# Kernel tuning notes

Hardware: AMD Instinct MI355X
Metric: run time of the kernel (lower is better)

The kernel has to match this reference:

```python
import math
import jax, jax.numpy as jnp
from jax import lax


D_MODEL = 2048
BATCH = 4
SEQ = 4096
DEPTH = 2

MEM_LEN = 256
RWKV_WIDTH = D_MODEL // 2
RWKV_HEAD = 64
RWKV_HEADS = RWKV_WIDTH // RWKV_HEAD
DECAY_LORA = 64
AAA_LORA = 64
GATE_LORA = 160
RWKV_COLS = 3 * RWKV_WIDTH + DECAY_LORA + AAA_LORA + GATE_LORA
DIFF_WIDTH = D_MODEL - RWKV_WIDTH
DIFF_VHEAD = 128
DIFF_HEADS = DIFF_WIDTH // DIFF_VHEAD
DIFF_QK = DIFF_VHEAD // 2
ROT_DIMS = DIFF_QK // 4
ROPE_THETA = 500000.0
N_IN = RWKV_COLS + 3 * DIFF_WIDTH
BLOCK_Q = 128
XATTN_HEADS = 4
XATTN_HEAD = 128
XATTN_WIDTH = XATTN_HEADS * XATTN_HEAD
PEER_HEADS = 8
PEER_KEYS = 128
PEER_EXPERTS = PEER_KEYS * PEER_KEYS
PEER_HALF = 128
PEER_TOPK = 16
PEER_CHUNK = 64
LN_EPS = 1e-5
GN_EPS = 64e-5
DEEPNORM_ALPHA = (2.0 * DEPTH) ** 0.25
DEEPNORM_BETA = (8.0 * DEPTH) ** -0.25


F32 = jnp.float32


def _f(t):
    return t.astype(F32)


def layer_norm(x, w, b):
    xf = _f(x)
    mu = xf.mean(-1, keepdims=True)
    var = jnp.mean(jnp.square(xf - mu), -1, keepdims=True)
    return ((xf - mu) * lax.rsqrt(var + LN_EPS) * _f(w) + _f(b)).astype(x.dtype)


def rwkv7_scan(r, w, k, v, a, b):
    def step(state, inp):
        r_t, w_t, k_t, v_t, a_t, b_t = inp
        sa = jnp.einsum('bhij,bhj->bhi', state, a_t)
        state = (state * w_t[:, :, None, :] + sa[..., None] * b_t[:, :, None, :]
                 + v_t[..., None] * k_t[:, :, None, :])
        y = jnp.einsum('bhij,bhj->bhi', state, r_t)
        return state, y
    B, S, H, N = r.shape
    xs = tuple(jnp.moveaxis(t, 1, 0) for t in (r, w, k, v, a, b))
    s0 = jnp.zeros((B, H, N, N), F32)
    _, ys = lax.scan(step, s0, xs)
    return jnp.moveaxis(ys, 0, 1)


def rwkv7_time_mix(p, shift_mu, w0, w_up, a0, a_up, g_up, k_k, k_a, r_k, lnx_w, lnx_b):
    B, S, _ = p.shape
    H, N, C = RWKV_HEADS, RWKV_HEAD, RWKV_WIDTH
    pf = _f(p)
    p_prev = jnp.pad(pf, ((0, 0), (1, 0), (0, 0)))[:, :-1]
    pf = pf + (p_prev - pf) * _f(shift_mu)
    r = pf[..., :C]
    k = pf[..., C:2 * C]
    v = pf[..., 2 * C:3 * C]
    o = 3 * C
    wd = pf[..., o:o + DECAY_LORA]
    o += DECAY_LORA
    ad = pf[..., o:o + AAA_LORA]
    o += AAA_LORA
    gd = pf[..., o:o + GATE_LORA]
    w_log = -jax.nn.softplus(-(_f(w0) + jnp.tanh(wd) @ _f(w_up))) - 0.5
    decay = jnp.exp(-jnp.exp(w_log))
    iclr = jax.nn.sigmoid(_f(a0) + ad @ _f(a_up))
    g = jax.nn.sigmoid(gd) @ _f(g_up)
    heads = lambda t: t.reshape(B, S, H, N)
    kk = heads(k * _f(k_k))
    kk = kk / jnp.maximum(jnp.linalg.norm(kk, axis=-1, keepdims=True), 1e-12)
    k = k * (1.0 + (iclr - 1.0) * _f(k_a))
    rh, kh, vh, ih = heads(r), heads(k), heads(v), heads(iclr)
    y = rwkv7_scan(rh, heads(decay), kh, vh, -kk, kk * ih)
    mu = y.mean(-1, keepdims=True)
    var = jnp.mean(jnp.square(y - mu), -1, keepdims=True)
    y = ((y - mu) * lax.rsqrt(var + GN_EPS)).reshape(B, S, C) * _f(lnx_w) + _f(lnx_b)
    bonus = jnp.sum(rh * kh * _f(r_k), -1, keepdims=True) * vh
    return (y + bonus.reshape(B, S, C)) * g


def partial_rope(t, cos, sin):
    half = ROT_DIMS // 2
    t1 = t[..., :half]
    t2 = t[..., half:ROT_DIMS]
    return jnp.concatenate([t1 * cos - t2 * sin, t2 * cos + t1 * sin, t[..., ROT_DIMS:]], -1)


def diff_attention(q, k, v, positions, lam_q1, lam_k1, lam_q2, lam_k2, subln_w, layer_idx):
    B, S, _ = q.shape
    H = DIFF_HEADS
    q = q.reshape(B, S, H, 2, DIFF_QK)
    k = k.reshape(B, S, H, 2, DIFF_QK)
    v = v.reshape(B, S, H, DIFF_VHEAD).transpose(0, 2, 1, 3)
    inv_freq = ROPE_THETA ** (-(jnp.arange(0, ROT_DIMS, 2, dtype=F32) / ROT_DIMS))
    ang = _f(positions)[..., None] * inv_freq
    cos = jnp.cos(ang)[:, :, None, None, :].astype(q.dtype)
    sin = jnp.sin(ang)[:, :, None, None, :].astype(q.dtype)
    q = partial_rope(q, cos, sin).transpose(0, 2, 3, 1, 4)
    k = partial_rope(k, cos, sin).transpose(0, 2, 3, 1, 4)
    lam_init = 0.8 - 0.6 * math.exp(-0.3 * layer_idx)
    lam = (jnp.exp(jnp.sum(_f(lam_q1) * _f(lam_k1))) - jnp.exp(jnp.sum(_f(lam_q2) * _f(lam_k2)))
           + lam_init)
    scale = DIFF_QK ** -0.5
    outs = []
    for i in range(S // BLOCK_Q):
        start, end = i * BLOCK_Q, (i + 1) * BLOCK_Q
        qb = q[:, :, :, start:end]
        kb = k[:, :, :, :end]
        vb = v[:, :, :end]
        s = jnp.einsum('bhcqd,bhckd->bhcqk', qb, kb, preferred_element_type=F32) * scale
        qpos = start + jnp.arange(BLOCK_Q)
        kpos = jnp.arange(end)
        s = jnp.where(kpos[None, :] <= qpos[:, None], s, -jnp.inf)
        pr = jax.nn.softmax(s, axis=-1)
        attn = pr[:, :, 0] - lam * pr[:, :, 1]
        outs.append(jnp.einsum('bhqk,bhkd->bhqd', attn.astype(vb.dtype), vb,
                               preferred_element_type=F32))
    o = jnp.concatenate(outs, axis=2)
    o = o * lax.rsqrt(jnp.mean(jnp.square(o), -1, keepdims=True) + LN_EPS) * _f(subln_w)
    o = o * (1.0 - lam_init)
    return o.transpose(0, 2, 1, 3).reshape(B, S, DIFF_WIDTH)


def memory_cross_attention(x, mem, wq, wk, wv, wo):
    B, S, _ = x.shape
    M = mem.shape[1]
    q = (x @ wq).reshape(B, S, XATTN_HEADS, XATTN_HEAD)
    k = (mem @ wk).reshape(B, M, XATTN_HEADS, XATTN_HEAD)
    v = (mem @ wv).reshape(B, M, XATTN_HEADS, XATTN_HEAD)
    s = jnp.einsum('bshd,bmhd->bhsm', q, k, preferred_element_type=F32) * (XATTN_HEAD ** -0.5)
    pr = jax.nn.softmax(s, axis=-1).astype(v.dtype)
    o = jnp.einsum('bhsm,bmhd->bshd', pr, v).reshape(B, S, XATTN_WIDTH)
    return o @ wo


def peer_ffn(x, pq, subkeys, peer_u, peer_v):
    B, S, D = x.shape
    T = B * S
    K = PEER_TOPK
    xt = x.reshape(T, D)
    q = (xt @ pq).reshape(T, PEER_HEADS, 2, PEER_HALF)
    s = jnp.einsum('thcd,ckd->thck', q, subkeys, preferred_element_type=F32)
    sv, si = lax.top_k(s, K)
    cand = (sv[:, :, 0, :, None] + sv[:, :, 1, None, :]).reshape(T, PEER_HEADS, K * K)
    fv, fi = lax.top_k(cand, K)
    i1 = jnp.take_along_axis(si[:, :, 0], fi // K, axis=-1)
    i2 = jnp.take_along_axis(si[:, :, 1], fi % K, axis=-1)
    experts = (i1 * PEER_KEYS + i2).reshape(T, PEER_HEADS * K)
    gates = jax.nn.softmax(fv, axis=-1).reshape(T, PEER_HEADS * K)
    n_chunks = T // PEER_CHUNK

    def chunk(args):
        xc, ec, gc = args
        hc = jnp.einsum('cd,ced->ce', xc, peer_u[ec], preferred_element_type=F32)
        ac = jax.nn.gelu(hc, approximate=False) * gc
        return jnp.einsum('ce,ced->cd', ac.astype(xc.dtype), peer_v[ec])

    y = lax.map(chunk, (xt.reshape(n_chunks, PEER_CHUNK, D),
                        experts.reshape(n_chunks, PEER_CHUNK, -1),
                        gates.reshape(n_chunks, PEER_CHUNK, -1)))
    return y.reshape(B, S, D).astype(x.dtype)


def setup_inputs(seed: int = 0) -> dict:
    key = jax.random.key(seed)
    ks = jax.random.split(key, 40)
    L = DEPTH
    nrm = lambda k, shape, sc: jax.random.normal(k, shape, F32) * sc
    gain = lambda k, shape: 1.0 + 0.05 * jax.random.normal(k, shape, F32)
    positions = (jnp.arange(SEQ, dtype=jnp.int32)[None, :]
                 + jax.random.randint(ks[2], (BATCH, 1), 0, 1024, dtype=jnp.int32))
    return {
        'x': nrm(ks[0], (BATCH, SEQ, D_MODEL), 1.0),
        'mem': nrm(ks[1], (BATCH, MEM_LEN, D_MODEL), 1.0),
        'positions': positions,
        'w_in': nrm(ks[3], (L, D_MODEL, N_IN), D_MODEL ** -0.5),
        'shift_mu': jax.random.uniform(ks[4], (L, RWKV_COLS), F32),
        'w0': jax.random.uniform(ks[5], (L, RWKV_WIDTH), F32, -6.0, 1.0),
        'w_up': nrm(ks[6], (L, DECAY_LORA, RWKV_WIDTH), 0.5 * DECAY_LORA ** -0.5),
        'a0': nrm(ks[7], (L, RWKV_WIDTH), 0.5),
        'a_up': nrm(ks[8], (L, AAA_LORA, RWKV_WIDTH), AAA_LORA ** -0.5),
        'g_up': nrm(ks[9], (L, GATE_LORA, RWKV_WIDTH), GATE_LORA ** -0.5),
        'k_k': 0.85 + 0.05 * jax.random.normal(ks[10], (L, RWKV_WIDTH), F32),
        'k_a': gain(ks[11], (L, RWKV_WIDTH)),
        'r_k': nrm(ks[12], (L, RWKV_HEADS, RWKV_HEAD), 0.1),
        'lnx_w': gain(ks[13], (L, RWKV_WIDTH)),
        'lnx_b': nrm(ks[14], (L, RWKV_WIDTH), 0.01),
        'lam_q1': nrm(ks[15], (L, DIFF_QK), 0.1),
        'lam_k1': nrm(ks[16], (L, DIFF_QK), 0.1),
        'lam_q2': nrm(ks[17], (L, DIFF_QK), 0.1),
        'lam_k2': nrm(ks[18], (L, DIFF_QK), 0.1),
        'subln_w': gain(ks[19], (L, DIFF_VHEAD)),
        'w_out': nrm(ks[20], (L, D_MODEL, D_MODEL), DEEPNORM_BETA * D_MODEL ** -0.5),
        'ln1_w': gain(ks[21], (L, D_MODEL)),
        'ln1_b': nrm(ks[22], (L, D_MODEL), 0.01),
        'xq': nrm(ks[23], (L, D_MODEL, XATTN_WIDTH), D_MODEL ** -0.5),
        'xk': nrm(ks[24], (L, D_MODEL, XATTN_WIDTH), D_MODEL ** -0.5),
        'xv': nrm(ks[25], (L, D_MODEL, XATTN_WIDTH), D_MODEL ** -0.5),
        'xo': nrm(ks[26], (L, XATTN_WIDTH, D_MODEL), DEEPNORM_BETA * XATTN_WIDTH ** -0.5),
        'ln2_w': gain(ks[27], (L, D_MODEL)),
        'ln2_b': nrm(ks[28], (L, D_MODEL), 0.01),
        'pq': nrm(ks[29], (L, D_MODEL, PEER_HEADS * 2 * PEER_HALF), D_MODEL ** -0.5),
        'subkeys': nrm(ks[30], (L, 2, PEER_KEYS, PEER_HALF), PEER_HALF ** -0.5),
        'peer_u': nrm(ks[31], (L, PEER_EXPERTS, D_MODEL), D_MODEL ** -0.5),
        'peer_v': nrm(ks[32], (L, PEER_EXPERTS, D_MODEL), DEEPNORM_BETA * PEER_HEADS ** -0.5),
        'ln3_w': gain(ks[33], (L, D_MODEL)),
        'ln3_b': nrm(ks[34], (L, D_MODEL), 0.01),
    }


def reference(x, mem, positions, w_in, shift_mu, w0, w_up, a0, a_up, g_up, k_k, k_a, r_k,
              lnx_w, lnx_b, lam_q1, lam_k1, lam_q2, lam_k2, subln_w, w_out, ln1_w, ln1_b,
              xq, xk, xv, xo, ln2_w, ln2_b, pq, subkeys, peer_u, peer_v, ln3_w, ln3_b):
    for l in range(DEPTH):
        proj = x @ w_in[l]
        p_rwkv = proj[..., :RWKV_COLS]
        o = RWKV_COLS
        q = proj[..., o:o + DIFF_WIDTH]
        k = proj[..., o + DIFF_WIDTH:o + 2 * DIFF_WIDTH]
        v = proj[..., o + 2 * DIFF_WIDTH:o + 3 * DIFF_WIDTH]
        y_a = rwkv7_time_mix(p_rwkv, shift_mu[l], w0[l], w_up[l], a0[l], a_up[l], g_up[l],
                             k_k[l], k_a[l], r_k[l], lnx_w[l], lnx_b[l])
        y_b = diff_attention(q, k, v, positions, lam_q1[l], lam_k1[l], lam_q2[l], lam_k2[l],
                             subln_w[l], l)
        mix = jnp.concatenate([y_a, y_b], axis=-1).astype(x.dtype) @ w_out[l]
        x = layer_norm(DEEPNORM_ALPHA * x + mix, ln1_w[l], ln1_b[l])
        xa = memory_cross_attention(x, mem, xq[l], xk[l], xv[l], xo[l])
# ... rest of the reference not shown
```

## Files before the change

kernel.hip:

```cpp
#include <hip/hip_runtime.h>
#include <hip/hip_bf16.h>
#include <hip/hip_cooperative_groups.h>
#include <stdint.h>
#include <stdio.h>
#include <string.h>
#include <stddef.h>
namespace cg = cooperative_groups;

typedef unsigned short u16;
typedef __attribute__((ext_vector_type(8))) short bf16x8;
typedef __attribute__((ext_vector_type(4))) float f32x4;
typedef __attribute__((ext_vector_type(2))) float f32x2;
typedef __attribute__((ext_vector_type(4))) unsigned int u32x4;

#define D_MODEL 2048
#define BATCH 4
#define SEQ 4096
#define NTOK (BATCH * SEQ)
#define DEPTH 2
#define MEM_LEN 256
#define RW 1024
#define RH 16
#define RCOLS 3360
#define N_IN 6432
// ... 965 lines not shown
#pragma unroll
  for (int s = 0; s < 4; ++s) qf[s] = *(const bf16x8*)(a.Q + qrow * 1024 + h * 128 + c * 64 + 16 * s + 8 * hh);
  f32x16 O[4];
  float m = -INFINITY, l = 0.f;
#pragma unroll
  for (int t = 0; t < 4; ++t)
#pragma unroll
    for (int r = 0; r < 16; ++r) O[t][r] = 0.f;
  const int nkt = 4 * qb + 4;
  unsigned koff[1], voff[2];
  {
    int row = 8 * wave + (lane >> 3);
    int chunk = (lane & 7) ^ ((row >> 1) & 7);
    koff[0] = (unsigned)(row * 1024 + chunk * 8);
  }
#pragma unroll
  for (int i = 0; i < 2; ++i) {
    int row = 8 * (wave * 2 + i) + (lane >> 3);
    int chunk = (lane & 7) ^ ((row >> 1) & 7);
    voff[i] = (unsigned)(row * NTOK + chunk * 8);
  }
  const u16* kbase = a.K + (size_t)b * SEQ * 1024 + h * 128 + c * 64;
  const u16* vbase = a.Vt + (size_t)h * 128 * NTOK + (size_t)b * SEQ;
#define A2_STAGE(BUF, KT) { \
    __builtin_amdgcn_global_load_lds((const unsigned*)(kbase + (size_t)(KT) * 64 * 1024 + koff[0]), (unsigned*)(shm + (BUF) * 24576 + wave * 1024), 16, 0, 0); \
    _Pragma("unroll") for (int i = 0; i < 2; ++i) \
      __builtin_amdgcn_global_load_lds((const unsigned*)(vbase + (KT) * 64 + voff[i]), (unsigned*)(shm + (BUF) * 24576 + 8192 + (wave * 2 + i) * 1024), 16, 0, 0); }
#define A2_KFRAG(BASE, T_, s_) (*(const bf16x8*)((BASE) + (32 * (T_) + q) * 128 + (((2 * (s_) + hh) ^ (((32 * (T_) + q) >> 1) & 7)) << 4)))
#define A2_VFRAG(BASE, t_, s2_) (*(const bf16x8*)((BASE) + (32 * (t_) + q) * 128 + (((2 * (s2_) + hh) ^ (((32 * (t_) + q) >> 1) & 7)) << 4)))
#define A2_EXPQ(J) { _Pragma("unroll") for (int r_ = 0; r_ < 8; r_ += 2) { \
      float p0 = __builtin_amdgcn_exp2f(S[(J) >> 1][((J) & 1) * 8 + r_]), p1 = __builtin_amdgcn_exp2f(S[(J) >> 1][((J) & 1) * 8 + r_ + 1]); \
      ps += p0 + p1; pk[(J) >> 1][((J) & 1) * 4 + (r_ >> 1)] = pack2(p0, p1); } }
#define A2_PV(VF, J) { u32x4 pw_ = (u32x4){pk[(J) >> 1][((J) & 1) * 4 + 0], pk[(J) >> 1][((J) & 1) * 4 + 1], pk[(J) >> 1][((J) & 1) * 4 + 2], pk[(J) >> 1][((J) & 1) * 4 + 3]}; \
      bf16x8 pf = __builtin_bit_cast(bf16x8, pw_); \
      _Pragma("unroll") for (int t = 0; t < 4; ++t) O[t] = __builtin_amdgcn_mfma_f32_32x32x16_bf16(VF[t], pf, O[t], 0, 0, 0); }
#define A2_TILE(BUF, KT) { \
    const unsigned char* vim = shm + (BUF) * 24576 + 8192; const unsigned char* kimn = shm + (((BUF) + 1) & 3) * 24576; \
      \
      \
    const float negm = ((KT) == 0) ? 0.f : -m; \
    f32x16 S[2]; \
    _Pragma("unroll") for (int T = 0; T < 2; ++T) { \
      _Pragma("unroll") for (int r = 0; r < 16; ++r) S[T][r] = negm; \
      _Pragma("unroll") for (int s = 0; s < 4; ++s) S[T] = __builtin_amdgcn_mfma_f32_32x32x16_bf16(kf[T][s], qf[s], S[T], 0, 0, 0); } \
    bf16x8 vfa[4], vfb[4]; \
    _Pragma("unroll") for (int t = 0; t < 4; ++t) vfa[t] = A2_VFRAG(vim, t, 0); \
    __builtin_amdgcn_sched_barrier(0); \
    if ((KT) * 64 + 63 > q0) {     \
      _Pragma("unroll") for (int T = 0; T < 2; ++T) _Pragma("unroll") for (int r = 0; r < 16; ++r) { \
        int key = (KT) * 64 + 32 * T + 8 * (r >> 2) + 4 * hh + (r & 3); if (key > q0 + q) S[T][r] = -INFINITY; } } \
    float mx = -INFINITY; \
    _Pragma("unroll") for (int T = 0; T < 2; ++T) _Pragma("unroll") for (int r = 0; r < 16; ++r) mx = fmaxf(mx, S[T][r]); \
    mx = fmaxf(mx, __shfl_xor(mx, 32)); \
    if ((KT) == 0) {               \
      m = mx; \
      _Pragma("unroll") for (int T = 0; T < 2; ++T) _Pragma("unroll") for (int r = 0; r < 16; ++r) S[T][r] -= mx; \
    } else if (__any(mx > 6.0f)) {     \
      const float d = fmaxf(mx, 0.f); \
      const float alpha = __builtin_amdgcn_exp2f(-d); \
      m += d; l *= alpha; \
      _Pragma("unroll") for (int t = 0; t < 4; ++t) _Pragma("unroll") for (int r = 0; r < 16; ++r) O[t][r] *= alpha; \
      _Pragma("unroll") for (int T = 0; T < 2; ++T) _Pragma("unroll") for (int r = 0; r < 16; ++r) S[T][r] -= d; } \
    float ps = 0.f; \
    uint32_t pk[2][8]; \
    A2_EXPQ(0); \
    __builtin_amdgcn_sched_barrier(0); \
    _Pragma("unroll") for (int t = 0; t < 4; ++t) vfb[t] = A2_VFRAG(vim, t, 1); \
    kf[0][0] = A2_KFRAG(kimn, 0, 0); kf[0][1] = A2_KFRAG(kimn, 0, 1); \
    A2_EXPQ(1); A2_PV(vfa, 0); \
    __builtin_amdgcn_sched_barrier(0); \
    _Pragma("unroll") for (int t = 0; t < 4; ++t) vfa[t] = A2_VFRAG(vim, t, 2); \
    kf[0][2] = A2_KFRAG(kimn, 0, 2); kf[0][3] = A2_KFRAG(kimn, 0, 3); \
    A2_EXPQ(2); A2_PV(vfb, 1); \
    __builtin_amdgcn_sched_barrier(0); \
    _Pragma("unroll") for (int t = 0; t < 4; ++t) vfb[t] = A2_VFRAG(vim, t, 3); \
    kf[1][0] = A2_KFRAG(kimn, 1, 0); kf[1][1] = A2_KFRAG(kimn, 1, 1); \
    A2_EXPQ(3); A2_PV(vfa, 2); \
    __builtin_amdgcn_sched_barrier(0); \
    kf[1][2] = A2_KFRAG(kimn, 1, 2); kf[1][3] = A2_KFRAG(kimn, 1, 3); \
    A2_PV(vfb, 3); \
    __builtin_amdgcn_sched_barrier(0); \
    l += ps; }
  __syncthreads();
  A2_STAGE(0, 0);
  A2_STAGE(1, 1);
  A2_STAGE(2, 2);
  asm volatile("s_waitcnt vmcnt(3)" ::: "memory");
  asm volatile("s_waitcnt lgkmcnt(0)" ::: "memory");
  __builtin_amdgcn_s_barrier();
  {
    bf16x8 kf[2][4];
#pragma unroll
    for (int T = 0; T < 2; ++T)
#pragma unroll
      for (int s = 0; s < 4; ++s) kf[T][s] = A2_KFRAG(shm, T, s);
    int buf = 0;
    for (int kt = 0; kt < nkt; ++kt) {
      if (kt + 3 < nkt) A2_STAGE((buf + 3) & 3, kt + 3);
      A2_TILE(buf, kt);
      if (kt + 3 < nkt) asm volatile("s_waitcnt vmcnt(3)" ::: "memory"); else asm volatile("s_waitcnt vmcnt(0)" ::: "memory");
      asm volatile("s_waitcnt lgkmcnt(0)" ::: "memory");
      __builtin_amdgcn_s_barrier();
      buf = (buf + 1) & 3;
    }
  }
#undef A2_KFRAG
#undef A2_VFRAG
#undef A2_EXPQ
#undef A2_PV
#undef A2_STAGE
#undef A2_TILE
  const float inv = 1.f / (l + __shfl_xor(l, 32));
  float* urow = u1 + qrow * 1024 + h * 128;
  if (c == 0) {
#pragma unroll
    for (int t = 0; t < 4; ++t)
#pragma unroll
      for (int g = 0; g < 4; ++g) {
        const int dv = 32 * t + 8 * g + 4 * hh;
        *(f32x4*)(urow + dv) = (f32x4){O[t][4 * g] * inv, O[t][4 * g + 1] * inv, O[t][4 * g + 2] * inv, O[t][4 * g + 3] * inv};
      }
    return;
  }
  float s1 = 0.f, s2 = 0.f;
  for (int j = 0; j < 64; ++j) { s1 += a.lq1[j] * a.lk1[j]; s2 += a.lq2[j] * a.lk2[j]; }
  const float lam = expf(s1) - expf(s2) + a.lam_init;
  const float c1 = lam * inv;
  float ss = 0.f;
#pragma unroll
  for (int t = 0; t < 4; ++t)
#pragma unroll
    for (int g = 0; g < 4; ++g) {
      const int dv = 32 * t + 8 * g + 4 * hh;
      f32x4 u4 = *(const f32x4*)(urow + dv);
#pragma unroll
      for (int i = 0; i < 4; ++i) { float o = u4[i] - c1 * O[t][4 * g + i]; O[t][4 * g + i] = o; ss += o * o; }
    }
  ss += __shfl_xor(ss, 32);
  const float rn = rsqrtf(ss * (1.f / 128.f) + 1e-5f) * (1.f - a.lam_init);
  u16* orow = a.O + qrow * a.ldo + a.ocol0 + h * 128;
#pragma unroll
  for (int t = 0; t < 4; ++t)
#pragma unroll
    for (int g = 0; g < 4; ++g) {
      const int dv = 32 * t + 8 * g + 4 * hh;
      f32x4 w4 = *(const f32x4*)(a.subw + dv);
      uint2 ov;
      ov.x = pack2(O[t][4 * g + 0] * rn * w4[0], O[t][4 * g + 1] * rn * w4[1]);
      ov.y = pack2(O[t][4 * g + 2] * rn * w4[2], O[t][4 * g + 3] * rn * w4[3]);
      *(uint2*)(orow + dv) = ov;
    }
}

__device__ __forceinline__ uint32_t fkey(float f) {
  uint32_t u = __float_as_uint(f);
  return (u & 0x80000000u) ? ~u : (u | 0x80000000u);
}
template <int E>
__device__ __forceinline__ void top16_select(const uint32_t (&key)[E], bool (&sel)[E], int lane) {
  uint32_t prefix = 0;
  int k = 16, R = 64 * E, b = 31;
  for (; b >= 0; --b) {
    uint32_t cand = prefix | (1u << b);
    int cnt = 0;
#pragma unroll
    for (int e = 0; e < E; ++e) cnt += __popcll(__ballot((key[e] >> b) == (cand >> b)));
    if (cnt >= k) { prefix = cand; R = cnt; } else { k -= cnt; R -= cnt; }
    if (R == k) break;
  }
  if (R == k) {
    int bb = b < 0 ? 0 : b;
#pragma unroll
    for (int e = 0; e < E; ++e) sel[e] = (key[e] >> bb) >= (prefix >> bb);
    return;
  }
  int taken = 0;
  uint64_t lt = (lane == 0) ? 0ull : (~0ull >> (64 - lane));
#pragma unroll
  for (int e = 0; e < E; ++e) {
    bool eq = key[e] == prefix;
    uint64_t bm = __ballot(eq);
    int rank = taken + __popcll(bm & lt);
    sel[e] = (key[e] > prefix) || (eq && rank < k);
    taken += __popcll(bm);
  }
}
template <int CTRL>
__device__ __forceinline__ uint32_t dpp_u(uint32_t x) { return (uint32_t)__builtin_amdgcn_update_dpp(0, (int)x, CTRL, 0xf, 0xf, true); }
__device__ __forceinline__ uint32_t wave_max_u32(uint32_t x) {
  x = max(x, dpp_u<0xB1>(x));
  x = max(x, dpp_u<0x4E>(x));
  x = max(x, dpp_u<0x141>(x));
  x = max(x, dpp_u<0x140>(x));
  const uint32_t r0 = (uint32_t)__builtin_amdgcn_readlane((int)x, 0), r1 = (uint32_t)__builtin_amdgcn_readlane((int)x, 16);
  const uint32_t r2 = (uint32_t)__builtin_amdgcn_readlane((int)x, 32), r3 = (uint32_t)__builtin_amdgcn_readlane((int)x, 48);
  return max(max(r0, r1), max(r2, r3));
}
template <int NCH, int E>
__device__ __forceinline__ void top16_select_n(const uint32_t (&key)[NCH][E], bool (&sel)[NCH][E], int lane) {
  uint32_t prefix[NCH];
  int cntp[NCH];
#pragma unroll
  for (int c = 0; c < NCH; ++c) {
    uint32_t m = key[c][0];
#pragma unroll
    for (int e = 1; e < E; ++e) m = max(m, key[c][e]);
    prefix[c] = wave_max_u32(m) & 0xFF800000u;
    cntp[c] = 0;
  }
  int need = NCH;
  for (int j = 0; j < 6 && need != 0; ++j) {
    need = 0;
#pragma unroll
    for (int c = 0; c < NCH; ++c) {
      if (cntp[c] < 16) {
        if (j != 0) prefix[c] = prefix[c] >= 0x00800000u ? prefix[c] - 0x00800000u : 0u;
        int cnt = 0;
#pragma unroll
        for (int e = 0; e < E; ++e) cnt += __popcll(__ballot(key[c][e] >= prefix[c]));
        cntp[c] = cnt;
        need += (cnt < 16);
      }
    }
  }
  uint32_t startbit = 0x00400000u;
  if (need != 0) {
#pragma unroll
    for (int c = 0; c < NCH; ++c) { prefix[c] = 0; cntp[c] = 64 * E; }
    startbit = 0x80000000u;
  }
  int tot0 = 0;
#pragma unroll
  for (int c = 0; c < NCH; ++c) tot0 += cntp[c];
  if (tot0 != 16 * NCH)
  for (uint32_t bit = startbit; bit != 0u; bit >>= 1) {
    int tot = 0;
#pragma unroll
    for (int c = 0; c < NCH; ++c) {
      const uint32_t cand = prefix[c] | bit;
      int cnt = 0;
#pragma unroll
      for (int e = 0; e < E; ++e) cnt += __popcll(__ballot(key[c][e] >= cand));
      const bool up = cnt >= 16;
      prefix[c] = up ? cand : prefix[c];
      cntp[c] = up ? cnt : cntp[c];
      tot += cntp[c];
    }
    if (tot == 16 * NCH) break;
  }
  const uint64_t lt = (lane == 0) ? 0ull : (~0ull >> (64 - lane));
#pragma unroll
  for (int c = 0; c < NCH; ++c) {
    if (cntp[c] == 16) {
#pragma unroll
      for (int e = 0; e < E; ++e) sel[c][e] = key[c][e] >= prefix[c];
    } else {
      int ngt = 0;
#pragma unroll
      for (int e = 0; e < E; ++e) ngt += __popcll(__ballot(key[c][e] > prefix[c]));
      const int kk = 16 - ngt;
      int taken = 0;
#pragma unroll
      for (int e = 0; e < E; ++e) {
        bool eq = key[c][e] == prefix[c];
        uint64_t bm = __ballot(eq);
        sel[c][e] = (key[c][e] > prefix[c]) || (eq && taken + __popcll(bm & lt) < kk);
        taken += __popcll(bm);
      }
    }
  }
}
__device__ __forceinline__ void d_peer_topk(const float* __restrict__ scores, int* __restrict__ experts, float* __restrict__ gates, const int bid0, const int nb0, unsigned char* smem) {
  const int bid = sfresh(bid0), nb = sfresh(nb0);
  const int tidf = tid_fresh();
  int lane = tidf & 63, wave = tidf >> 6;
  float (*sv)[2][16] = (float (*)[2][16])(smem + wave * 512);
  int (*si)[2][16] = (int (*)[2][16])(smem + NWV * 512 + wave * 512);
  const uint64_t lt = (lane == 0) ? 0ull : (~0ull >> (64 - lane));
  for (int it0 = (bid * NWV + wave) * 2; it0 < NTOK * 8; it0 += nb * NWV * 2) {
    float s[4][2]; uint32_t key[4][2]; bool sel[4][2];
#pragma unroll
    for (int u = 0; u < 2; ++u) {
      const int it = it0 + u, t = it >> 3, h = it & 7;
      const float* sp = scores + (size_t)t * 2048 + h * 256;
#pragma unroll
      for (int c = 0; c < 2; ++c) { s[u * 2 + c][0] = sp[c * 128 + lane]; s[u * 2 + c][1] = sp[c * 128 + 64 + lane]; }
    }
#pragma unroll
    for (int c = 0; c < 4; ++c) { key[c][0] = fkey(s[c][0]); key[c][1] = fkey(s[c][1]); }
    top16_select_n<4, 2>(key, sel, lane);
#pragma unroll
    for (int c = 0; c < 4; ++c) {
      int base = 0;
#pragma unroll
      for (int e = 0; e < 2; ++e) {
        uint64_t bm = __ballot(sel[c][e]);
        if (sel[c][e]) { int p = base + __popcll(bm & lt); sv[c >> 1][c & 1][p] = s[c][e]; si[c >> 1][c & 1][p] = lane + 64 * e; }
        base += __popcll(bm);
      }
    }
    __builtin_amdgcn_wave_barrier();
    __threadfence_block();
    float cv[2][4]; uint32_t ck[2][4]; bool csel[2][4];
#pragma unroll
    for (int u = 0; u < 2; ++u)
#pragma unroll
// ... 485 lines not shown
__device__ __forceinline__ T ldarg() {
  unsigned long long v;
  asm volatile("s_load_dwordx2 %0, %1, %2\n\ts_waitcnt lgkmcnt(0)" : "=s"(v) : "s"(__builtin_amdgcn_kernarg_segment_ptr()), "i"(OFF) : "memory");
  return (T)(__attribute__((address_space(1))) void*)v;
}
#define LP(field) ldarg<decltype(MegaParams::field), (unsigned)offsetof(MegaParams, field)>()
#ifndef REPEAT_MASK
#define REPEAT_MASK 0
#endif
#ifndef PROBE_EXMASK
#define PROBE_EXMASK -1
#endif
#define REP(bit) for (int rep_ = 0; rep_ < (((REPEAT_MASK) >> (bit)) & 1) + 1; ++rep_)
#define SMEM_BYTES 131072
__global__ __launch_bounds__(NT, 2) void mega(MegaParams p, int ph_lo, int ph_hi) {
  int ph = 0;
  __shared__ __attribute__((aligned(1024))) unsigned char smem_all[SMEM_BYTES + 16];
  unsigned char* smem = smem_all;
  volatile LAS unsigned* st = (volatile LAS unsigned*)(smem_all + SMEM_BYTES);
  const int bid = blockIdx.x, nb = gridDim.x;
  if (threadIdx.x < 4) st[threadIdx.x] = 0u;
  if (bid == 0 && ph_hi - ph_lo > 1) { unsigned* bw = LP(bar); for (int i = threadIdx.x; i < XCD_BAR_WORDS; i += NT) bw[i] = 0u; }
  __syncthreads();
  XcdBarrier xb_;
  const size_t T = NTOK;

  if (ph >= ph_lo && ph < ph_hi) {
  d_cvt(LP(x_in), LP(xb), T * 2048 / 8, bid, nb, smem);
  d_cvt(LP(mem), LP(memb), (size_t)BATCH * MEM_LEN * 2048 / 8, bid, nb, smem);
  d_rope_table(LP(positions), LP(ropetab), bid, nb, smem);
  }

  for (int l = 0; l < DEPTH; ++l) {
    const float* xres = (l == 0) ? LP(x_in) : LP(X);
    u16* wupT = LP(loraT); u16* aupT = LP(loraT) + 1024 * 64; u16* gupT = LP(loraT) + 2 * 1024 * 64;
    if (ph >= ph_lo && ph < ph_hi) {
    REP(6) {
    d_cvt_t(LP(w_in) + (size_t)l * 2048 * N_IN, LP(WinT), 2048, N_IN, 2048, bid, nb, smem);
    d_cvt_t(LP(w_out) + (size_t)l * 2048 * 2048, LP(WoutT), 2048, 2048, 2048, bid, nb, smem);
    d_cvt_t(LP(xq) + (size_t)l * 2048 * 512, LP(xqT), 2048, 512, 2048, bid, nb, smem);
    d_cvt_t(LP(xk) + (size_t)l * 2048 * 512, LP(xkT), 2048, 512, 2048, bid, nb, smem);
    d_cvt_t(LP(xv) + (size_t)l * 2048 * 512, LP(xvT), 2048, 512, 2048, bid, nb, smem);
    d_cvt_t(LP(xo) + (size_t)l * 512 * 2048, LP(xoT), 512, 2048, 512, bid, nb, smem);
    d_cvt_t(LP(pq) + (size_t)l * 2048 * 2048, LP(pqT), 2048, 2048, 2048, bid, nb, smem);
    d_cvt_t(LP(w_up) + (size_t)l * 64 * 1024, wupT, 64, 1024, 64, bid, nb, smem);
    d_cvt_t(LP(a_up) + (size_t)l * 64 * 1024, aupT, 64, 1024, 64, bid, nb, smem);
    d_cvt_t(LP(g_up) + (size_t)l * 160 * 1024, gupT, 160, 1024, 192, bid, nb, smem);
    { const int tz = tid_fresh(); for (int c = sfresh(bid); c < 1024 * 32 / NT; c += nb) { const int i = c * NT + tz; gupT[(size_t)(i >> 5) * 192 + 160 + (i & 31)] = 0; } }
    { const int tz = tid_fresh(); const float* sk = LP(subkeys) + (size_t)l * 2 * 128 * 128; u16* bd = LP(skb);
      for (int c = sfresh(bid); c < 256 * 256 / NT; c += nb) {
        const int i = c * NT + tz;
        int n = i >> 8, k = i & 255;
        bd[i] = ((n >> 7) == (k >> 7)) ? f2bf(sk[(size_t)(n >> 7) * 16384 + (n & 127) * 128 + (k & 127)]) : (u16)0;
      } }
    }
    }
    if (ph >= ph_lo && ph + 1 < ph_hi) { if (l == 0) { cg::this_grid().sync(); xb_ = xcd_barrier_post(LP(bar), st); } else xcd_barrier(xb_); }
    ++ph;

    if (ph >= ph_lo && ph < ph_hi) {
    REP(0) {
      int base = 0;
      (void)base;
      gemm8(smem, G8Gemm{LP(xb), LP(WinT), 2048, 2048, NTOK, RCOLS, 2048}, G8EpiF32{LP(proj), RCOLS, RCOLS}, bid, nb);
      gemm8(smem, G8Gemm{LP(xb), LP(WinT) + (size_t)RCOLS * 2048, 2048, 2048, NTOK, 2048, 2048}, G8EpiRope{LP(ropetab), LP(Qb), LP(Kb)}, bid, nb);
      gemm8(smem, G8Gemm{LP(WinT) + (size_t)(RCOLS + 2048) * 2048, LP(xb), 2048, 2048, 1024, NTOK, 2048}, G8EpiBf16{LP(Vt), NTOK, 1}, bid, nb);
    }
    }
    if (ph >= ph_lo && ph + 1 < ph_hi) xcd_barrier(xb_);
    ++ph;
    if (ph >= ph_lo && ph < ph_hi) {
    REP(7) d_rwkv_prep1(LP(proj), LP(shift_mu) + (size_t)l * RCOLS, LP(lin), bid, nb, smem);
    }
    if (ph >= ph_lo && ph + 1 < ph_hi) xcd_barrier(xb_);
    ++ph;
    if (ph >= ph_lo && ph < ph_hi) {
    REP(0) {
      int base = 0;
      base = gemm_run<0>(mk_gemm(LP(lin), LORA_LD, wupT, 64, NTOK, 1024, 64, LP(lw), nullptr, 1024), base, bid, nb, smem);
      base = gemm_run<0>(mk_gemm(LP(lin) + 64, LORA_LD, aupT, 64, NTOK, 1024, 64, LP(la), nullptr, 1024), base, bid, nb, smem);
      base = gemm_run<0>(mk_gemm(LP(lin) + 128, LORA_LD, gupT, 192, NTOK, 1024, 192, LP(gate), nullptr, 1024), base, bid, nb, smem);
    }
    }
    if (ph >= ph_lo && ph + 1 < ph_hi) xcd_barrier(xb_);
    ++ph;
    if (ph >= ph_lo && ph < ph_hi) {
    {
      Prep2Args a;
      a.proj = LP(proj); a.mu = LP(shift_mu) + (size_t)l * RCOLS; a.lw = LP(lw); a.la = LP(la);
      a.w0 = LP(w0) + l * RW; a.a0 = LP(a0) + l * RW; a.k_k = LP(k_k) + l * RW; a.k_a = LP(k_a) + l * RW; a.r_k = LP(r_k) + l * RW;
      a.wrec = LP(wrec); a.prec = LP(prec); a.bon = LP(bon);
      REP(7) d_rwkv_prep2(a, bid, nb, smem);
    }
    }
    if (ph >= ph_lo && ph + 1 < ph_hi) xcd_barrier(xb_);
    ++ph;
    if (ph >= ph_lo && ph < ph_hi) {
    {
      TabCvt tc; tc.pu = nullptr; tc.pv = nullptr; tc.Ub = LP(Ub); tc.Vb = LP(Vb); tc.usinv = LP(usinv); tc.vsinv = LP(vsinv);
      if (nb == SCAN_ITEMS) { tc.pu = LP(peer_u) + (size_t)l * 16384 * 2048; tc.pv = LP(peer_v) + (size_t)l * 16384 * 2048; }
      REP(3) d_rwkv_scan(LP(wrec), LP(prec), LP(yraw), tc, bid, nb, smem);
    }
    }
    if (ph >= ph_lo && ph < ph_hi) {
    {
      AttnArgs a;
      a.Q = LP(Qb); a.ldq = 1024; a.K = LP(Kb); a.ldk = 1024; a.Vt = LP(Vt); a.ldv = NTOK; a.O = LP(cat); a.ldo = 2048; a.ocol0 = 1024;
      a.nb = BATCH; a.nh = 8; a.sq = SEQ; a.sk = SEQ; a.scale = 0.125f;
      a.lq1 = LP(lam_q1) + l * 64; a.lk1 = LP(lam_k1) + l * 64; a.lq2 = LP(lam_q2) + l * 64; a.lk2 = LP(lam_k2) + l * 64;
      a.subw = LP(subln_w) + l * 128; a.lam_init = (l == 0) ? 0.2f : 0.35550906759096927f; a.Qf0 = a.Qf1 = nullptr;
      if (nb == 256) {
        REP(1) {
          const int xcd = bid & 7, slot = bid >> 3;
          const int bh = xcd * 4 + (slot >> 3), g = slot & 7;
          for (int k = 1; k >= 0; --k) {
            const int qb = k ? (15 - g) : g;
            attn2_item(a, LP(la), bh / 8, bh % 8, qb, 0, smem);
            attn2_item(a, LP(la), bh / 8, bh % 8, qb, 1, smem);
          }
        }
      } else {
        REP(1) for (int i = bid; i < 512; i += nb) {
          const int qb = 15 - (i >> 5), bh = i & 31;
          attn2_item(a, LP(la), bh / 8, bh % 8, qb, 0, smem);
          attn2_item(a, LP(la), bh / 8, bh % 8, qb, 1, smem);
        }
      }
    }
    }
    if (ph >= ph_lo && ph + 1 < ph_hi) xcd_barrier(xb_);
    ++ph;
    if (ph >= ph_lo && ph < ph_hi) {
    REP(7) d_rwkv_post(LP(yraw), LP(proj), LP(shift_mu) + (size_t)l * RCOLS, LP(bon), LP(gate), LP(lnx_w) + l * RW, LP(lnx_b) + l * RW, LP(cat), bid, nb, smem);
    }
    if (ph >= ph_lo && ph + 1 < ph_hi) xcd_barrier(xb_);
    ++ph;
    if (ph >= ph_lo && ph < ph_hi) {
    gemm8(smem, G8Gemm{LP(cat), LP(WoutT), 2048, 2048, NTOK, 2048, 2048}, G8EpiRes{LP(X), xres, 2048, ALPHA}, bid, nb);
    }
    if (ph >= ph_lo && ph + 1 < ph_hi) xcd_barrier(xb_);
    ++ph;
    if (ph >= ph_lo && ph < ph_hi) {
    REP(5) d_ln(LP(X), LP(ln1_w) + l * 2048, LP(ln1_b) + l * 2048, nullptr, LP(xb), LP(lnstat), NTOK, bid, nb, smem);
    }
    if (ph >= ph_lo && ph + 1 < ph_hi) xcd_barrier(xb_);
    ++ph;
    if (ph >= ph_lo && ph < ph_hi) {
    REP(0) {
      int base = 0;
      (void)base;
      gemm8(smem, G8Gemm{LP(xb), LP(xqT), 2048, 2048, NTOK, 512, 1024}, G8EpiF32{LP(qx0), 512, 512}, bid, nb);
      gemm8(smem, G8Gemm{LP(xb) + 1024, LP(xqT) + 1024, 2048, 2048, NTOK, 512, 1024}, G8EpiF32{LP(qx1), 512, 512}, (bid + 128) % nb, nb);
      gemm8(smem, G8Gemm{LP(memb), LP(xkT), 2048, 2048, BATCH * MEM_LEN, 512, 2048}, G8EpiBf16{LP(Kx), 512, 0}, bid, nb);
      gemm8(smem, G8Gemm{LP(xvT), LP(memb), 2048, 2048, 512, BATCH * MEM_LEN, 2048}, G8EpiBf16{LP(Vxt), BATCH * MEM_LEN, 0}, (bid + 8) % nb, nb);
    }
    }
    if (ph >= ph_lo && ph + 1 < ph_hi) xcd_barrier(xb_);
    ++ph;
    if (ph >= ph_lo && ph < ph_hi) {
    {
      AttnArgs a;
      a.Q = nullptr; a.Qf0 = LP(qx0); a.Qf1 = LP(qx1); a.ldq = 512; a.K = LP(Kx); a.ldk = 512; a.Vt = LP(Vxt); a.ldv = BATCH * MEM_LEN; a.O = LP(ox); a.ldo = 512; a.ocol0 = 0;
      a.nb = BATCH; a.nh = 4; a.sq = SEQ; a.sk = MEM_LEN; a.scale = 0.08838834764831845f;
      a.lq1 = a.lk1 = a.lq2 = a.lk2 = a.subw = nullptr; a.lam_init = 0.f;
      const int nitems = BATCH * 4 * (SEQ / 64);
      const int grp = tid_fresh() >> 8;
      REP(2) for (int it0 = bid * 2; it0 < nitems; it0 += nb * 2) {
        int it = it0 + grp;
        int qt = it / 16, bh = it % 16;
        attn_item<128, 1, false>(a, bh / 4, bh % 4, qt, (u16*)(smem + grp * 46080));
      }
    }
    }
    if (ph >= ph_lo && ph + 1 < ph_hi) xcd_barrier(xb_);
    ++ph;
    if (ph >= ph_lo && ph < ph_hi) {
    gemm8(smem, G8Gemm{LP(ox), LP(xoT), 512, 512, NTOK, 2048, 512}, G8EpiResLn{LP(X), LP(lnstat), LP(ln1_w) + l * 2048, LP(ln1_b) + l * 2048, 2048, ALPHA}, bid, nb);
    }
    if (ph >= ph_lo && ph + 1 < ph_hi) xcd_barrier(xb_);
    ++ph;
    if (ph >= ph_lo && ph < ph_hi) {
    d_ln(LP(X), LP(ln2_w) + l * 2048, LP(ln2_b) + l * 2048, LP(X), LP(xb), nullptr, NTOK, bid, nb, smem);
    if (nb != SCAN_ITEMS) {
    REP(6) d_cvt_fp4<true>(LP(peer_u) + (size_t)l * 16384 * 2048, LP(Ub), LP(usinv), 16384, bid, nb, smem);
    REP(6) d_cvt_fp4<false>(LP(peer_v) + (size_t)l * 16384 * 2048, LP(Vb), LP(vsinv), 16384, bid, nb, smem);
    }
    }
    if (ph >= ph_lo && ph + 1 < ph_hi) xcd_barrier(xb_);
    ++ph;
    if (ph >= ph_lo && ph < ph_hi) {
    REP(0) gemm8(smem, G8Gemm{LP(xb), LP(pqT), 2048, 2048, NTOK, 2048, 2048}, G8EpiBf16{LP(qp), 2048, 0}, bid, nb);
    }
    if (ph >= ph_lo && ph + 1 < ph_hi) xcd_barrier(xb_);
    ++ph;
    if (ph >= ph_lo && ph < ph_hi) {
    REP(0) {
      int base = 0;
      gemm8(smem, G8Gemm{LP(qp), LP(skb), 2048, 256, NTOK, 2048, 256, 256 * 2, 1}, G8EpiF32{LP(scores), 2048, 2048}, bid, nb);
    }
    }
    if (ph >= ph_lo && ph + 1 < ph_hi) xcd_barrier(xb_);
    ++ph;
    if (ph >= ph_lo && ph < ph_hi) {
    {
      PeerArgs a;
      a.x = LP(X); a.xb = LP(xb); a.scores = LP(scores); a.U = LP(Ub); a.V = LP(Vb); a.usinv = LP(usinv); a.vsinv = LP(vsinv);
      a.lnw = LP(ln3_w) + l * 2048; a.lnb = LP(ln3_b) + l * 2048;
      bool last = (l == DEPTH - 1);
      a.outf = last ? LP(out) : LP(X);
      a.outb = last ? nullptr : LP(xb); a.exmask = -1;
      if ((REPEAT_MASK >> 4) & 1) { PeerArgs d = a; d.outf = LP(out); d.outb = nullptr; d.exmask = PROBE_EXMASK; d_peer(d, bid, nb, smem); }
      d_peer(a, bid, nb, smem);
    }
    }
    if (l + 1 < DEPTH && ph >= ph_lo && ph + 1 < ph_hi) xcd_barrier(xb_);
    ++ph;
  }
}

static inline size_t al(size_t x) { return (x + 255) & ~(size_t)255; }

extern "C" void kernel_launch(void* const* d_in, const int* in_sizes, int n_in, void* d_out, int out_size, void* d_ws, size_t ws_size,
                              hipStream_t stream) {
  MegaParams p;
  memset(&p, 0, sizeof(p));
  p.x_in = (const float*)d_in[0]; p.mem = (const float*)d_in[1]; p.positions = (const int*)d_in[2]; p.w_in = (const float*)d_in[3];
  p.shift_mu = (const float*)d_in[4]; p.w0 = (const float*)d_in[5]; p.w_up = (const float*)d_in[6]; p.a0 = (const float*)d_in[7];
  p.a_up = (const float*)d_in[8]; p.g_up = (const float*)d_in[9]; p.k_k = (const float*)d_in[10]; p.k_a = (const float*)d_in[11];
  p.r_k = (const float*)d_in[12]; p.lnx_w = (const float*)d_in[13]; p.lnx_b = (const float*)d_in[14]; p.lam_q1 = (const float*)d_in[15];
  p.lam_k1 = (const float*)d_in[16]; p.lam_q2 = (const float*)d_in[17]; p.lam_k2 = (const float*)d_in[18]; p.subln_w = (const float*)d_in[19];
  p.w_out = (const float*)d_in[20]; p.ln1_w = (const float*)d_in[21]; p.ln1_b = (const float*)d_in[22]; p.xq = (const float*)d_in[23];
  p.xk = (const float*)d_in[24]; p.xv = (const float*)d_in[25]; p.xo = (const float*)d_in[26]; p.ln2_w = (const float*)d_in[27];
  p.ln2_b = (const float*)d_in[28]; p.pq = (const float*)d_in[29]; p.subkeys = (const float*)d_in[30]; p.peer_u = (const float*)d_in[31];
  p.peer_v = (const float*)d_in[32]; p.ln3_w = (const float*)d_in[33]; p.ln3_b = (const float*)d_in[34];
  p.out = (float*)d_out;

  char* ws = (char*)d_ws;
  size_t off = 0;
  auto carve = [&](size_t bytes) { char* q = ws + off; off += al(bytes); return q; };
  const size_t T = NTOK;
  p.bar = (unsigned*)carve(XCD_BAR_WORDS * 4);
  p.X = (float*)carve(T * 2048 * 4);
  p.lnstat = (float*)carve(T * 2 * 4);
  p.xb = (u16*)carve(T * 2048 * 2);
  p.memb = (u16*)carve((size_t)BATCH * MEM_LEN * 2048 * 2);
  p.WinT = (u16*)carve((size_t)N_IN * 2048 * 2);
  p.WoutT = (u16*)carve((size_t)2048 * 2048 * 2);
  p.xqT = (u16*)carve((size_t)512 * 2048 * 2);
  p.xkT = (u16*)carve((size_t)512 * 2048 * 2);
  p.xvT = (u16*)carve((size_t)512 * 2048 * 2);
  p.xoT = (u16*)carve((size_t)2048 * 512 * 2);
  p.pqT = (u16*)carve((size_t)2048 * 2048 * 2);
  p.loraT = (u16*)carve((size_t)3 * 1024 * 192 * 2);
  p.skb = (u16*)carve((size_t)256 * 256 * 2);
  p.cat = (u16*)carve(T * 2048 * 2);
  p.Qb = (u16*)carve(T * 1024 * 2);
  p.Kb = (u16*)carve(T * 1024 * 2);
  p.Vt = (u16*)carve((size_t)1024 * T * 2);
  p.ropetab = (float*)carve(T * 16 * 4);
  p.Ub = (unsigned char*)carve((size_t)16384 * 1024);
  p.Vb = (unsigned char*)carve((size_t)16384 * 1024);
  p.usinv = (float*)carve(16384 * 4);
  p.vsinv = (float*)carve(16384 * 4);
  const size_t S0 = off;
  p.proj = (float*)carve(T * RCOLS * 4);
  p.lin = (u16*)carve(T * LORA_LD * 2);
  p.lw = (float*)carve(T * 1024 * 4);
  p.la = (float*)carve(T * 1024 * 4);
  p.gate = (float*)carve(T * 1024 * 4);
  p.bon = (float*)carve(T * RH * 4);
  const size_t S1 = off;
  p.prec = (u16*)carve(T * RH * 320 * 2);
  p.wrec = (float*)p.xb;
  size_t peak = off;
  p.yraw = p.lw;
  off = S0;
  p.qx0 = (float*)carve(T * 512 * 4);
  p.qx1 = (float*)carve(T * 512 * 4);
  p.Kx = (u16*)carve((size_t)1024 * 512 * 2);
  p.Vxt = (u16*)carve((size_t)512 * 1024 * 2);
  p.ox = (u16*)carve(T * 512 * 2);
  if (off > peak) peak = off;
  off = S0;
  p.qp = (u16*)carve(T * 2048 * 2);
  p.scores = (float*)carve(T * 2048 * 4);
  p.experts = (int*)carve(T * 128 * 4);
  p.gates = (float*)carve(T * 128 * 4);
  if (off > peak) peak = off;

  static int grid_blocks = 0;
  if (!grid_blocks) {
    int dev = 0, cus = 0, per_cu = 0;
    (void)hipGetDevice(&dev);
    (void)hipDeviceGetAttribute(&cus, hipDeviceAttributeMultiprocessorCount, dev);
    (void)hipOccupancyMaxActiveBlocksPerMultiprocessor(&per_cu, mega, NT, 0);
    if (per_cu > 1) per_cu = 1;
    if (per_cu < 1) per_cu = 1;
    grid_blocks = cus * per_cu;
  }
  if (peak > ws_size) { fprintf(stderr, "workspace too small: need %zu have %zu\n", peak, ws_size); return; }
  {
    int lo = 0, hi = 1 << 20;
    void* args[] = {&p, &lo, &hi};
    hipError_t e = hipLaunchCooperativeKernel((const void*)mega, dim3(grid_blocks), dim3(NT), args, 0, stream);
    if (e != hipSuccess) fprintf(stderr, "cooperative launch failed: %s (grid %d)\n", hipGetErrorString(e), grid_blocks);
  }
}
```

Before: 6.014 ms.

## Add specialized memory cross-attention kernel with whole-KV LDS staging for 256 blocks

Adds a dedicated cross-attention item for the 256-key memory attention. Each 512-thread block handles 256 queries of one batch-head. All four K/V tiles are loaded into LDS with async global_load_lds, and waits are staggered on vmcnt so compute on early tiles overlaps the later loads. Q is converted from the two fp32 halves to bf16 in registers, and the online-softmax rescale is skipped unless the max grows past a threshold. The V projection epilogue flag changes when nb==256, presumably to a swizzled layout, so this path is tied to a 256-block launch and carries numerical risk from the lazy rescaling.

Measured after the change: 6.000 ms. About the same (-0.2%).

```diff
diff --git a/kernel.hip b/kernel.hip
--- a/kernel.hip
+++ b/kernel.hip
@@ -1141,6 +1141,130 @@
     }
 }
 
+
+__device__ __forceinline__ void xattn2_item(const AttnArgs& a, int b, int h, int qb, unsigned char* shm) {
+  const int tid = tid_fresh(), lane = tid & 63, wave = tid >> 6;
+  const int q = lane & 31, hh = lane >> 5;
+  const int q0 = qb * 256 + wave * 32;
+  const size_t qrow = (size_t)b * SEQ + q0 + q;
+  const float qs = 0.08838834764831845f * 1.4426950408889634f;
+  f32x4 qa[8][2], qb2[8][2];
+  {
+    const float* q0p = a.Qf0 + qrow * 512 + h * 128 + 8 * hh;
+    const float* q1p = a.Qf1 + qrow * 512 + h * 128 + 8 * hh;
+#pragma unroll
+    for (int s = 0; s < 8; ++s) {
+      qa[s][0] = *(const f32x4*)(q0p + 16 * s); qa[s][1] = *(const f32x4*)(q0p + 16 * s + 4);
+      qb2[s][0] = *(const f32x4*)(q1p + 16 * s); qb2[s][1] = *(const f32x4*)(q1p + 16 * s + 4);
+    }
+  }
+  __syncthreads();
+#pragma unroll
+  for (int kt = 0; kt < 4; ++kt) {
+#pragma unroll
+    for (int i = 0; i < 2; ++i) {
+      const int n = wave * 2 + i;
+      { const int row = 4 * n + (lane >> 4), chunk = (lane & 15) ^ (row & 15);
+        const u16* src = a.K + ((size_t)(b * MEM_LEN + kt * 64 + row) * 512 + h * 128 + chunk * 8);
+        __builtin_amdgcn_global_load_lds((const unsigned*)src, (unsigned*)(shm + kt * 32768 + n * 1024), 16, 0, 0); }
+      { const int row = 8 * n + (lane >> 3), chunk = (lane & 7) ^ ((row >> 1) & 7);
+        const u16* src = a.Vt + ((size_t)(h * 128 + row) * (BATCH * MEM_LEN) + b * MEM_LEN + kt * 64 + chunk * 8);
+        __builtin_amdgcn_global_load_lds((const unsigned*)src, (unsigned*)(shm + kt * 32768 + 16384 + n * 1024), 16, 0, 0); }
+    }
+  }
+  bf16x8 qf[8];
+#pragma unroll
+  for (int s = 0; s < 8; ++s) {
+    const f32x4 a0 = qa[s][0], a1 = qa[s][1], b0 = qb2[s][0], b1 = qb2[s][1];
+    u32x4 w;
+    w[0] = pack2((a0[0] + b0[0]) * qs, (a0[1] + b0[1]) * qs); w[1] = pack2((a0[2] + b0[2]) * qs, (a0[3] + b0[3]) * qs);
+    w[2] = pack2((a1[0] + b1[0]) * qs, (a1[1] + b1[1]) * qs); w[3] = pack2((a1[2] + b1[2]) * qs, (a1[3] + b1[3]) * qs);
+    qf[s] = __builtin_bit_cast(bf16x8, w);
+  }
+  f32x16 O[4];
+  float m = 0.f, l = 0.f;
+#pragma unroll
+  for (int t = 0; t < 4; ++t)
+#pragma unroll
+    for (int r = 0; r < 16; ++r) O[t][r] = 0.f;
+#define XA_KFRAG(BASE, T_, s_) (*(const bf16x8*)((BASE) + (32 * (T_) + q) * 256 + (((2 * (s_) + hh) ^ ((32 * (T_) + q) & 15)) << 4)))
+#define XA_VFRAG(BASE, t_, s2_) (*(const bf16x8*)((BASE) + (32 * (t_) + q) * 128 + (((2 * (s2_) + hh) ^ (((32 * (t_) + q) >> 1) & 7)) << 4)))
+#define XA_EXPQ(J) { _Pragma("unroll") for (int r_ = 0; r_ < 8; r_ += 2) { \
+      float p0 = __builtin_amdgcn_exp2f(S[(J) >> 1][((J) & 1) * 8 + r_]), p1 = __builtin_amdgcn_exp2f(S[(J) >> 1][((J) & 1) * 8 + r_ + 1]); \
+      ps += p0 + p1; pk[(J) >> 1][((J) & 1) * 4 + (r_ >> 1)] = pack2(p0, p1); } }
+#define XA_PV(VF, J) { u32x4 pw_ = (u32x4){pk[(J) >> 1][((J) & 1) * 4 + 0], pk[(J) >> 1][((J) & 1) * 4 + 1], pk[(J) >> 1][((J) & 1) * 4 + 2], pk[(J) >> 1][((J) & 1) * 4 + 3]}; \
+      bf16x8 pf = __builtin_bit_cast(bf16x8, pw_); \
+      _Pragma("unroll") for (int t = 0; t < 4; ++t) O[t] = __builtin_amdgcn_mfma_f32_32x32x16_bf16(VF[t], pf, O[t], 0, 0, 0); }
+#define XA_TILE(KT) { \
+    const unsigned char* kim = shm + (KT) * 32768; const unsigned char* vim = kim + 16384; \
+    const float negm = ((KT) == 0) ? 0.f : -m; \
+    f32x16 S[2]; \
+    _Pragma("unroll") for (int T = 0; T < 2; ++T) { \
+      _Pragma("unroll") for (int r = 0; r < 16; ++r) S[T][r] = negm; \
+      bf16x8 ka[4], kb[4]; \
+      _Pragma("unroll") for (int s = 0; s < 4; ++s) ka[s] = XA_KFRAG(kim, T, s); \
+      _Pragma("unroll") for (int s = 0; s < 4; ++s) kb[s] = XA_KFRAG(kim, T, 4 + s); \
+      __builtin_amdgcn_sched_barrier(0); \
+      _Pragma("unroll") for (int s = 0; s < 4; ++s) S[T] = __builtin_amdgcn_mfma_f32_32x32x16_bf16(ka[s], qf[s], S[T], 0, 0, 0); \
+      _Pragma("unroll") for (int s = 0; s < 4; ++s) S[T] = __builtin_amdgcn_mfma_f32_32x32x16_bf16(kb[s], qf[4 + s], S[T], 0, 0, 0); \
+      __builtin_amdgcn_sched_barrier(0); } \
+    bf16x8 vfa[4], vfb[4]; \
+    _Pragma("unroll") for (int t = 0; t < 4; ++t) vfa[t] = XA_VFRAG(vim, t, 0); \
+    float mx = -INFINITY; \
+    _Pragma("unroll") for (int T = 0; T < 2; ++T) _Pragma("unroll") for (int r = 0; r < 16; ++r) mx = fmaxf(mx, S[T][r]); \
+    mx = fmaxf(mx, __shfl_xor(mx, 32)); \
+    if ((KT) == 0) { \
+      m = mx; \
+      _Pragma("unroll") for (int T = 0; T < 2; ++T) _Pragma("unroll") for (int r = 0; r < 16; ++r) S[T][r] -= mx; \
+    } else if (__any(mx > 6.0f)) { \
+      const float d = fmaxf(mx, 0.f); \
+      const float alpha = __builtin_amdgcn_exp2f(-d); \
+      m += d; l *= alpha; \
+      _Pragma("unroll") for (int t = 0; t < 4; ++t) _Pragma("unroll") for (int r = 0; r < 16; ++r) O[t][r] *= alpha; \
+      _Pragma("unroll") for (int T = 0; T < 2; ++T) _Pragma("unroll") for (int r = 0; r < 16; ++r) S[T][r] -= d; } \
+    float ps = 0.f; \
+    uint32_t pk[2][8]; \
+    XA_EXPQ(0); \
+    __builtin_amdgcn_sched_barrier(0); \
+    _Pragma("unroll") for (int t = 0; t < 4; ++t) vfb[t] = XA_VFRAG(vim, t, 1); \
+    XA_EXPQ(1); XA_PV(vfa, 0); \
+    __builtin_amdgcn_sched_barrier(0); \
+    _Pragma("unroll") for (int t = 0; t < 4; ++t) vfa[t] = XA_VFRAG(vim, t, 2); \
+    XA_EXPQ(2); XA_PV(vfb, 1); \
+    __builtin_amdgcn_sched_barrier(0); \
+    _Pragma("unroll") for (int t = 0; t < 4; ++t) vfb[t] = XA_VFRAG(vim, t, 3); \
+    XA_EXPQ(3); XA_PV(vfa, 2); \
+    __builtin_amdgcn_sched_barrier(0); \
+    XA_PV(vfb, 3); \
+    __builtin_amdgcn_sched_barrier(0); \
+    l += ps; }
+  asm volatile("s_waitcnt vmcnt(12)" ::: "memory"); __builtin_amdgcn_s_barrier();
+  XA_TILE(0);
+  asm volatile("s_waitcnt vmcnt(8)" ::: "memory"); __builtin_amdgcn_s_barrier();
+  XA_TILE(1);
+  asm volatile("s_waitcnt vmcnt(4)" ::: "memory"); __builtin_amdgcn_s_barrier();
+  XA_TILE(2);
+  asm volatile("s_waitcnt vmcnt(0)" ::: "memory"); __builtin_amdgcn_s_barrier();
+  XA_TILE(3);
+#undef XA_KFRAG
+#undef XA_VFRAG
+#undef XA_EXPQ
+#undef XA_PV
+#undef XA_TILE
+  const float inv = 1.f / (l + __shfl_xor(l, 32));
+  u16* orow = a.O + qrow * a.ldo + a.ocol0 + h * 128;
+#pragma unroll
+  for (int t = 0; t < 4; ++t)
+#pragma unroll
+    for (int g = 0; g < 4; ++g) {
+      const int dv = 32 * t + 8 * g + 4 * hh;
+      uint2 ov;
+      ov.x = pack2(O[t][4 * g + 0] * inv, O[t][4 * g + 1] * inv);
+      ov.y = pack2(O[t][4 * g + 2] * inv, O[t][4 * g + 3] * inv);
+      *(uint2*)(orow + dv) = ov;
+    }
+}
+
 __device__ __forceinline__ uint32_t fkey(float f) {
   uint32_t u = __float_as_uint(f);
   return (u & 0x80000000u) ? ~u : (u | 0x80000000u);
@@ -1932,7 +2056,7 @@
       gemm8(smem, G8Gemm{LP(xb), LP(xqT), 2048, 2048, NTOK, 512, 1024}, G8EpiF32{LP(qx0), 512, 512}, bid, nb);
       gemm8(smem, G8Gemm{LP(xb) + 1024, LP(xqT) + 1024, 2048, 2048, NTOK, 512, 1024}, G8EpiF32{LP(qx1), 512, 512}, (bid + 128) % nb, nb);
       gemm8(smem, G8Gemm{LP(memb), LP(xkT), 2048, 2048, BATCH * MEM_LEN, 512, 2048}, G8EpiBf16{LP(Kx), 512, 0}, bid, nb);
-      gemm8(smem, G8Gemm{LP(xvT), LP(memb), 2048, 2048, 512, BATCH * MEM_LEN, 2048}, G8EpiBf16{LP(Vxt), BATCH * MEM_LEN, 0}, (bid + 8) % nb, nb);
+      gemm8(smem, G8Gemm{LP(xvT), LP(memb), 2048, 2048, 512, BATCH * MEM_LEN, 2048}, G8EpiBf16{LP(Vxt), BATCH * MEM_LEN, nb == 256 ? 1 : 0}, (bid + 8) % nb, nb);
     }
     }
     if (ph >= ph_lo && ph + 1 < ph_hi) xcd_barrier(xb_);
@@ -1945,10 +2069,14 @@
       a.lq1 = a.lk1 = a.lq2 = a.lk2 = a.subw = nullptr; a.lam_init = 0.f;
       const int nitems = BATCH * 4 * (SEQ / 64);
       const int grp = tid_fresh() >> 8;
+      if (nb == 256) {
+        REP(2) { const int bh = (bid & 7) * 2 + ((bid >> 3) >> 4), qb = (bid >> 3) & 15; xattn2_item(a, bh / 4, bh % 4, qb, smem); }
+      } else {
       REP(2) for (int it0 = bid * 2; it0 < nitems; it0 += nb * 2) {
         int it = it0 + grp;
         int qt = it / 16, bh = it % 16;
         attn_item<128, 1, false>(a, bh / 4, bh % 4, qt, (u16*)(smem + grp * 46080));
+      }
       }
     }
     }
```
